# Optimization experiments

Measured on AMD Instinct MI355X. Metric: run time of the kernel, lower is better.

## Reference

```python
"""Hybrid bidirectional encoder layer (DEPTH layers) applied to two request batches with shared weights.

Inputs:  x_prompt (BATCH, SEQ, D_MODEL), x_sample (DEC_BATCH, DEC_SEQ, D_MODEL), parameters.
Outputs: (y_prompt (BATCH, SEQ, D_MODEL), y_sample (DEC_BATCH, DEC_SEQ, D_MODEL)).

Per layer:
  x = x + 1/2 SwiGLU_1(RMSNorm(x))                                  (macaron half-step FFN)
  h = RMSNorm(x); P = h @ W_in  -> [gMLP u|v, diff-attn q|k|v, branch gates]
  A = chunked spatial gating  u * (W_s RMSNorm(v) + b)  over 128-token chunks, 8 channel groups
  B = differential attention (QK-norm, T5 relative bias, learned lambda, per-head RMSNorm)
  x = x + W_o( sigmoid(g_a) * A W_pa + sigmoid(g_b) * B W_pb )
  x = x + 1/2 SwiGLU_2(RMSNorm(x))
  x = RMSNorm(x)                                                     (Conformer block-final norm)
"""
import math
import jax
import jax.numpy as jnp
from jax import lax

D_MODEL = 1024
BATCH = 16
SEQ = 2048
DEPTH = 1
DEC_BATCH = 4
DEC_SEQ = 4096

D_FF = 2816
CHUNK = 128
A_WIDTH = 512
A_GROUPS = 8
A_GROUP_DIM = A_WIDTH // A_GROUPS
B_HEADS = 4
HEAD_DIM = 64
B_QK = B_HEADS * 2 * HEAD_DIM
B_V = B_HEADS * 2 * HEAD_DIM
Q_BLOCK = 128
N_BUCKETS = 32
MAX_DISTANCE = 128
IN_COLS = 2 * A_WIDTH + 2 * B_QK + B_V + 2 * D_MODEL
EPS = 1e-6


def rms_norm(x, g):
    xf = x.astype(jnp.float32)
    y = xf * lax.rsqrt(jnp.mean(xf * xf, axis=-1, keepdims=True) + EPS)
    return (y * g.astype(jnp.float32)).astype(x.dtype)


def swiglu_ffn(x, w_in, w_out):
    gate, up = jnp.split(x @ w_in, 2, axis=-1)
    return (jax.nn.silu(gate) * up) @ w_out


def rel_position_bucket(rel):
    half = N_BUCKETS // 2
    max_exact = half // 2
    bucket = jnp.where(rel > 0, half, 0).astype(jnp.int32)
    n = jnp.abs(rel)
    nf = jnp.maximum(n, 1).astype(jnp.float32)
    large = max_exact + (jnp.log(nf / max_exact) / math.log(MAX_DISTANCE / max_exact)
                         * (half - max_exact)).astype(jnp.int32)
    large = jnp.minimum(large, half - 1)
    return bucket + jnp.where(n < max_exact, n, large)


def spatial_gating(u, v, norm_g, w_s, b_s):
    B, S, _ = v.shape
    vc = rms_norm(v, norm_g).reshape(B, S // CHUNK, CHUNK, A_GROUPS, A_GROUP_DIM)
    s = jnp.einsum('gts,bcsgd->bctgd', w_s, vc) + b_s.T[None, None, :, :, None]
    return u * s.reshape(B, S, A_WIDTH)


def diff_attention(q, k, v, lam, rel_bias):
    B, S, H, _, dh = q.shape
    nq = S // Q_BLOCK
    qb = jnp.moveaxis(q.reshape(B, nq, Q_BLOCK, H, 2, dh), 1, 0)
    kpos = jnp.arange(S, dtype=jnp.int32)

    def one_block(args):
        qblk, start = args
        logits = jnp.einsum('bqhcd,bkhcd->bhcqk', qblk, k,
                            preferred_element_type=jnp.float32)
        qpos = start + jnp.arange(Q_BLOCK, dtype=jnp.int32)
        bias = rel_bias[rel_position_bucket(kpos[None, :] - qpos[:, None])].astype(jnp.float32)
        logits = logits + jnp.transpose(bias, (2, 0, 1))[None, :, None]
        p = jax.nn.softmax(logits, axis=-1)
        w = p[:, :, 0] - lam * p[:, :, 1]
        return jnp.einsum('bhqk,bkhe->bqhe', w.astype(v.dtype), v)

    starts = jnp.arange(nq, dtype=jnp.int32) * Q_BLOCK
    out = lax.map(one_block, (qb, starts))
    return jnp.moveaxis(out, 0, 1).reshape(B, S, H, 2 * dh)


def encoder_layer(x, layer_idx, rel_bias, ffn1_norm, ffn1_w_in, ffn1_w_out, mix_norm, w_in,
                  gate_bias, sgu_norm, sgu_w, sgu_b, q_norm, k_norm, lambda_q1, lambda_k1,
                  lambda_q2, lambda_k2, diff_subln, w_proj_a, w_proj_b, w_out,
                  ffn2_norm, ffn2_w_in, ffn2_w_out, final_norm):
    B, S, _ = x.shape
    x = x + 0.5 * swiglu_ffn(rms_norm(x, ffn1_norm), ffn1_w_in, ffn1_w_out)

    h = rms_norm(x, mix_norm)
    proj = h @ w_in
    c0 = 2 * A_WIDTH
    c1 = c0 + B_QK
    c2 = c1 + B_QK
    c3 = c2 + B_V
    uv, q, k, v, g = jnp.split(proj, [c0, c1, c2, c3], axis=-1)

    u, va = jnp.split(jax.nn.gelu(uv), 2, axis=-1)
    a_out = spatial_gating(u, va, sgu_norm, sgu_w, sgu_b)

    q = rms_norm(q.reshape(B, S, B_HEADS, 2, HEAD_DIM), q_norm) * (HEAD_DIM ** -0.5)
    k = rms_norm(k.reshape(B, S, B_HEADS, 2, HEAD_DIM), k_norm)
    v = v.reshape(B, S, B_HEADS, 2 * HEAD_DIM)
    lambda_init = 0.8 - 0.6 * math.exp(-0.3 * layer_idx)
    lam = (jnp.exp(jnp.sum(lambda_q1.astype(jnp.float32) * lambda_k1.astype(jnp.float32)))
           - jnp.exp(jnp.sum(lambda_q2.astype(jnp.float32) * lambda_k2.astype(jnp.float32)))
           + lambda_init)
    b_out = diff_attention(q, k, v, lam, rel_bias)
    b_out = (rms_norm(b_out, diff_subln) * (1.0 - lambda_init)).reshape(B, S, B_V)

    gates = jax.nn.sigmoid((g + gate_bias).astype(jnp.float32)).astype(x.dtype)
    g_a, g_b = jnp.split(gates, 2, axis=-1)
    merged = g_a * (a_out @ w_proj_a) + g_b * (b_out @ w_proj_b)
    x = x + merged @ w_out

    x = x + 0.5 * swiglu_ffn(rms_norm(x, ffn2_norm), ffn2_w_in, ffn2_w_out)
    return rms_norm(x, final_norm)


def setup_inputs(seed: int = 0) -> dict:
    key = jax.random.key(seed)
    ks = iter(jax.random.split(key, 40))
    nrm = lambda shape, s: jax.random.normal(next(ks), shape, jnp.float32) * s
    gain = lambda shape: 1.0 + nrm(shape, 0.01)
    L = DEPTH
    return {
        "x_prompt": nrm((BATCH, SEQ, D_MODEL), 1.0),
        "x_sample": nrm((DEC_BATCH, DEC_SEQ, D_MODEL), 1.0),
        "rel_bias": nrm((N_BUCKETS, B_HEADS), 0.5),
        "ffn1_norm": gain((L, D_MODEL)),
        "ffn1_w_in": nrm((L, D_MODEL, 2 * D_FF), D_MODEL ** -0.5),
        "ffn1_w_out": nrm((L, D_FF, D_MODEL), D_FF ** -0.5),
        "mix_norm": gain((L, D_MODEL)),
        "w_in": nrm((L, D_MODEL, IN_COLS), D_MODEL ** -0.5),
        "gate_bias": nrm((L, 2 * D_MODEL), 0.02),
        "sgu_norm": gain((L, A_WIDTH)),
        "sgu_w": nrm((L, A_GROUPS, CHUNK, CHUNK), CHUNK ** -0.5),
        "sgu_b": 1.0 + nrm((L, A_GROUPS, CHUNK), 0.02),
        "q_norm": gain((L, HEAD_DIM)),
        "k_norm": gain((L, HEAD_DIM)),
        "lambda_q1": nrm((L, HEAD_DIM), 0.1),
        "lambda_k1": nrm((L, HEAD_DIM), 0.1),
        "lambda_q2": nrm((L, HEAD_DIM), 0.1),
        "lambda_k2": nrm((L, HEAD_DIM), 0.1),
        "diff_subln": gain((L, 2 * HEAD_DIM)),
        "w_proj_a": nrm((L, A_WIDTH, D_MODEL), A_WIDTH ** -0.5),
        "w_proj_b": nrm((L, B_V, D_MODEL), B_V ** -0.5),
        "w_out": nrm((L, D_MODEL, D_MODEL), D_MODEL ** -0.5),
        "ffn2_norm": gain((L, D_MODEL)),
        "ffn2_w_in": nrm((L, D_MODEL, 2 * D_FF), D_MODEL ** -0.5),
        "ffn2_w_out": nrm((L, D_FF, D_MODEL), D_FF ** -0.5),
        "final_norm": gain((L, D_MODEL)),
    }


def reference(x_prompt, x_sample, rel_bias, ffn1_norm, ffn1_w_in, ffn1_w_out, mix_norm, w_in,
              gate_bias, sgu_norm, sgu_w, sgu_b, q_norm, k_norm, lambda_q1, lambda_k1,
              lambda_q2, lambda_k2, diff_subln, w_proj_a, w_proj_b, w_out,
              ffn2_norm, ffn2_w_in, ffn2_w_out, final_norm):
    y_prompt = x_prompt
    y_sample = x_sample
    for l in range(DEPTH):
        layer_params = (ffn1_norm[l], ffn1_w_in[l], ffn1_w_out[l], mix_norm[l], w_in[l],
                        gate_bias[l], sgu_norm[l], sgu_w[l], sgu_b[l], q_norm[l], k_norm[l],
                        lambda_q1[l], lambda_k1[l], lambda_q2[l], lambda_k2[l], diff_subln[l],
                        w_proj_a[l], w_proj_b[l], w_out[l], ffn2_norm[l], ffn2_w_in[l],
                        ffn2_w_out[l], final_norm[l])
        y_prompt = encoder_layer(y_prompt, l, rel_bias, *layer_params)
        y_sample = encoder_layer(y_sample, l, rel_bias, *layer_params)
    return (y_prompt, y_sample)
```

## Files before the change

kernel.hip:

```cpp
#include <hip/hip_runtime.h>
#include <hip/hip_cooperative_groups.h>
#include <cstdio>
#include <cstdint>
namespace cg = cooperative_groups;

#define LAS __attribute__((address_space(3)))
typedef unsigned short bf16_t;
typedef short bf16x8 __attribute__((ext_vector_type(8)));
typedef short s16x4 __attribute__((ext_vector_type(4)));
typedef float f32x4 __attribute__((ext_vector_type(4)));
typedef float f32x2 __attribute__((ext_vector_type(2)));
typedef unsigned u32x4 __attribute__((ext_vector_type(4)));
typedef unsigned u32x2 __attribute__((ext_vector_type(2)));
typedef __bf16 bf16x2_t __attribute__((ext_vector_type(2)));

constexpr int DM = 1024, DFF = 2816, MP = 32768, MS = 16384, MT = MP + MS;
constexpr int NSEQ_P = 16, SEQ_P = 2048, NSEQ_S = 4, SEQ_S = 4096;
constexpr int NA1 = 2560, NG = 2048, NIN = NA1 + NG;
constexpr float EPS = 1e-6f;
constexpr float LOG2E = 1.4426950408889634f;
constexpr float QSCALE = 0.125f * LOG2E;

constexpr size_t MiB = 1u << 20;
constexpr size_t WS_STA = 0, WS_STV = 3 * MiB;
constexpr size_t WS_W1IN = 6 * MiB;
constexpr size_t WS_W1OUT = WS_W1IN + (size_t)5632 * 1024 * 2;
constexpr size_t WS_WIN = WS_W1OUT + (size_t)1024 * 2816 * 2;
constexpr size_t WS_WP = WS_WIN + (size_t)4608 * 1024 * 2;
constexpr size_t WS_WO = WS_WP + (size_t)1024 * 1024 * 2;
constexpr size_t WS_W2IN = WS_WO + (size_t)1024 * 1024 * 2;
constexpr size_t WS_W2OUT = WS_W2IN + (size_t)5632 * 1024 * 2;
constexpr size_t WS_SGUW = WS_W2OUT + (size_t)1024 * 2816 * 2;
constexpr size_t WS_R = 53 * MiB;
static_assert(WS_SGUW + 8 * 128 * 128 * 2 <= WS_R, "weights fit");
constexpr size_t WS_XB = WS_R;
constexpr size_t WS_MG = WS_R + 192 * MiB;
constexpr size_t WS_UQ = WS_R + 96 * MiB;
constexpr size_t WS_XB2 = WS_UQ;
constexpr size_t WS_VA = WS_R + 192 * MiB;
constexpr size_t WS_KB = WS_R + 240 * MiB;
constexpr size_t WS_VB = WS_R + 288 * MiB;
constexpr size_t WS_GA = WS_R + 192 * MiB;
constexpr size_t WS_GB = WS_R + 288 * MiB;
constexpr size_t WS_ACT = WS_R + 192 * MiB;
constexpr size_t WS_END = WS_ACT + (size_t)MT * DFF * 2;
constexpr size_t WS_CTL = WS_END, CTL_BYTES = 16384;
static_assert(WS_CTL + CTL_BYTES <= 512 * MiB, "workspace");
constexpr int MISC_OFF = 131072;

constexpr int LDS_BYTES = 147456;

__device__ __forceinline__ unsigned cvtpk(float lo, float hi) { f32x2 v = {lo, hi}; bf16x2_t b = __builtin_convertvector(v, bf16x2_t); return __builtin_bit_cast(unsigned, b); }
__device__ __forceinline__ float bflo(unsigned w) { return __uint_as_float(w << 16); }
__device__ __forceinline__ float bfhi(unsigned w) { return __uint_as_float(w & 0xffff0000u); }
__device__ __forceinline__ float fast_rcp(float x) { return __builtin_amdgcn_rcpf(x); }
__device__ __forceinline__ float fast_exp2(float x) { return __builtin_amdgcn_exp2f(x); }
__device__ __forceinline__ float sigmoidf_(float x) { return fast_rcp(1.0f + fast_exp2(-LOG2E * x)); }
__device__ __forceinline__ float siluf_(float x) { return x * sigmoidf_(x); }
__device__ __forceinline__ float gelu_tanh(float x) { const float z = x + 0.044715f * x * x * x; return x * fast_rcp(1.0f + fast_exp2((-2.0f * 0.7978845608028654f * LOG2E) * z)); }
__device__ __forceinline__ f32x4 exp2_4(f32x4 t) { return (f32x4){fast_exp2(t[0]), fast_exp2(t[1]), fast_exp2(t[2]), fast_exp2(t[3])}; }
__device__ __forceinline__ f32x4 rcp_4(f32x4 t) { return (f32x4){fast_rcp(t[0]), fast_rcp(t[1]), fast_rcp(t[2]), fast_rcp(t[3])}; }
__device__ __forceinline__ f32x4 sig_from_negl2(f32x4 t) { return rcp_4(exp2_4(t) + 1.0f); }
__device__ __forceinline__ u32x2 pack4(f32x4 v) { u32x2 w; w.x = cvtpk(v[0], v[1]); w.y = cvtpk(v[2], v[3]); return w; }
__device__ __forceinline__ float wave_sum(float v) {
#pragma unroll
    for (int o = 1; o < 64; o <<= 1) v += __shfl_xor(v, o);
    return v;
}
__device__ __forceinline__ float rstd_from(const float* st, int row, int np, float inv_dim) {
    float s = 0.f;
    if (np == 1) s = st[(size_t)row * 16];
    else { const f32x4* p = (const f32x4*)(st + (size_t)row * 16);
#pragma unroll 4
        for (int i = 0; i < np / 4; ++i) { const f32x4 v = p[i]; s += (v[0] + v[1]) + (v[2] + v[3]); } }
    return __builtin_amdgcn_rsqf(s * inv_dim + EPS);
}


__device__ __forceinline__ void rstd8(const float* st, int rbase, int fq, float inv_dim, float (&rs)[2][4]) {
    f32x4 v[2][4];
#pragma unroll
    for (int ai = 0; ai < 2; ++ai)
#pragma unroll
        for (int m = 0; m < 4; ++m) v[ai][m] = *(const f32x4*)(st + (size_t)(rbase + ai * 128 + m * 16) * 16 + 4 * fq);
#pragma unroll
    for (int ai = 0; ai < 2; ++ai)
#pragma unroll
        for (int m = 0; m < 4; ++m) { float q = (v[ai][m][0] + v[ai][m][1]) + (v[ai][m][2] + v[ai][m][3]); q += __shfl_xor(q, 16); q += __shfl_xor(q, 32); rs[ai][m] = __builtin_amdgcn_rsqf(q * inv_dim + EPS); }
}

namespace pg8 {
constexpr int BM = 256, BK = 64, HALF = 128, HTB = HALF * BK * 2, STAGE_BYTES = 8 * HTB, NXCD = 8, WGM = 8;
__host__ __device__ __forceinline__ int lds_byte(int r, int c) { const int st = (r >> 4) * 2 + (c >> 5), rr = r & 15, cc = c & 31, ob = rr * 64 + cc * 2; return st * 1024 + (ob ^ (((ob >> 9) & 1) << 5)); }
__host__ __device__ __forceinline__ void stage_rc(int b, int& R, int& C) { const int st = b / 1024, sb = b % 1024, swz = sb ^ (((sb >> 9) & 1) << 5); R = (st >> 1) * 16 + swz / 64; C = (st & 1) * 32 + (swz % 64) / 2; }
__host__ __device__ __forceinline__ int perm32(int rho) { const int n = rho >> 4, i = rho & 15; return 8 * (i >> 2) + 4 * n + (i & 3); }

struct Unit { int pm, pn; };
struct Gemm { const bf16_t* A; const bf16_t* Bt; int M, N, K; };

struct StaticOrder {
    int nM, nN, nwg, G, c;
    __device__ void init(int M, int N, int G_, int c_) { nM = M / BM; nN = N / BM; nwg = nM * nN; G = G_; c = c_; }
    __device__ bool next(int i, Unit& u) const {
        const long L = (long)i * G + c; if (L >= nwg) return false;
        int wgid = (int)L; { const int q = nwg / NXCD, r = nwg % NXCD, xcd = wgid % NXCD, off = wgid / NXCD; wgid = (xcd < r ? xcd * (q + 1) : r * (q + 1) + (xcd - r) * q) + off; }
        const int nig = WGM * nN, gid = wgid / nig, fm = gid * WGM, gsz = (nM - fm) < WGM ? (nM - fm) : WGM;
        u.pm = fm + ((wgid % nig) % gsz); u.pn = (wgid % nig) / gsz; return true;
    }
};

template <class Epi>
__device__ __forceinline__ void gemm_phase(LAS unsigned char* lds, const Gemm g, const StaticOrder& S, const Epi& E) {
    const int tid = threadIdx.x, wid = __builtin_amdgcn_readfirstlane(tid >> 6), lane = tid & 63, wr = wid >> 2, wc = wid & 3, fr = lane & 15, fq = lane >> 4;
    const int K = g.K, nt = K / BK;
    unsigned voffA[2], voffB[2];
#pragma unroll
    for (int i = 0; i < 2; ++i) { int R, C; stage_rc(tid * 16 + i * 8192, R, C); const int Rb = (R & ~31) + perm32(R & 31);
        voffA[i] = (unsigned)(R * K + C) * 2u; voffB[i] = (unsigned)(Rb * K + C) * 2u; }
    const size_t kstep = (size_t)(BK * 2);
    const size_t hstep = (size_t)HALF * K * 2;
    const size_t tstep = 2 * hstep;
    const unsigned ldsw = (unsigned)wid * 1024u;
    const int aoff = lds_byte(wr * 64 + fr, fq * 8), boff = lds_byte(wc * 32 + fr, fq * 8);
#define PG8_SA(b, h) (((b) * 2 + (h)) * HTB)
#define PG8_SB(b, h) ((4 + (b) * 2 + (h)) * HTB)
#define PG8_STAGE(bufoff, gbase, voff) do { _Pragma("unroll") for (int _i = 0; _i < 2; ++_i) \
        __builtin_amdgcn_global_load_lds((const unsigned*)((const char*)(gbase) + (voff)[_i]), (LAS unsigned*)(lds + (bufoff) + ldsw + _i * 8192), 16, 0, 0); } while (0)
#define PG8_LDA(dst, b, h) do { _Pragma("unroll") for (int m = 0; m < 4; ++m) _Pragma("unroll") for (int k = 0; k < 2; ++k) dst[m][k] = *(const LAS bf16x8*)(lds + PG8_SA(b, h) + aoff + m * 2048 + k * 1024); } while (0)
#define PG8_LDB(dst, b, h) do { _Pragma("unroll") for (int n = 0; n < 2; ++n) _Pragma("unroll") for (int k = 0; k < 2; ++k) dst[n][k] = *(const LAS bf16x8*)(lds + PG8_SB(b, h) + boff + n * 2048 + k * 1024); } while (0)
#define PG8_MMA(ai, bj, At, Bt) do { __builtin_amdgcn_s_setprio(1); _Pragma("unroll") for (int m = 0; m < 4; ++m) _Pragma("unroll") for (int n = 0; n < 2; ++n) _Pragma("unroll") for (int k = 0; k < 2; ++k) \
        acc[ai][bj][m][n] = __builtin_amdgcn_mfma_f32_16x16x32_bf16(Bt[n][k], At[m][k], acc[ai][bj][m][n], 0, 0, 0); __builtin_amdgcn_s_setprio(0); } while (0)
#define PG8_WAIT_V(n) asm volatile("s_waitcnt vmcnt(" #n ")" ::: "memory")
#define PG8_WAIT_L(n) asm volatile("s_waitcnt lgkmcnt(" #n ")" ::: "memory")
#define PG8_BAR __builtin_amdgcn_s_barrier()
#define PG8_SCHED __builtin_amdgcn_sched_barrier(0)
    Unit cur, nxt; int ui = 0;
    if (!S.next(0, cur)) return;
    f32x4 acc[2][2][4][2];
#pragma unroll
    for (int a = 0; a < 2; ++a)
#pragma unroll
        for (int b = 0; b < 2; ++b)
#pragma unroll
            for (int m = 0; m < 4; ++m)
#pragma unroll
                for (int n = 0; n < 2; ++n) acc[a][b][m][n] = (f32x4){0.f, 0.f, 0.f, 0.f};
    bf16x8 At[4][2], B0[2][2], B1[2][2];
    const char* cA = (const char*)g.A + (size_t)cur.pm * tstep; const char* cB = (const char*)g.Bt + (size_t)cur.pn * tstep;
    PG8_STAGE(PG8_SB(0, 0), cB, voffB); PG8_STAGE(PG8_SB(0, 1), cB + hstep, voffB); PG8_STAGE(PG8_SA(0, 0), cA, voffA); PG8_STAGE(PG8_SA(0, 1), cA + hstep, voffA);
    if (wr == 1) PG8_BAR;
    PG8_WAIT_V(2); PG8_BAR;
    PG8_STAGE(PG8_SB(1, 0), cB + kstep, voffB); PG8_STAGE(PG8_SA(1, 0), cA + kstep, voffA); PG8_STAGE(PG8_SB(1, 1), cB + hstep + kstep, voffB);
    PG8_WAIT_V(6); PG8_BAR;
    for (;;) {
        const bool has_next = S.next(ui + 1, nxt);
        const char* nA = has_next ? (const char*)g.A + (size_t)nxt.pm * tstep : cA; const char* nB = has_next ? (const char*)g.Bt + (size_t)nxt.pn * tstep : cB;
        for (int t = 0; t < nt; t += 2) {
            const bool last = (t == nt - 2);
            const char* a1 = cA + (size_t)(t + 1) * kstep;
            const char* a2 = last ? nA : cA + (size_t)(t + 2) * kstep; const char* b2 = last ? nB : cB + (size_t)(t + 2) * kstep;
            const char* a3 = a2 + kstep; const char* b3 = b2 + kstep;
            if constexpr (Epi::MIDK > 0) { if (t == Epi::MIDK) E.mid(acc, cur, wr, wc, fr, fq); }
            PG8_LDB(B0, 0, 0); PG8_LDB(B1, 0, 1); PG8_SCHED; PG8_LDA(At, 0, 0); PG8_STAGE(PG8_SA(1, 1), a1 + hstep, voffA);
            PG8_WAIT_V(8); PG8_WAIT_L(0); PG8_BAR; PG8_MMA(0, 0, At, B0); PG8_MMA(0, 1, At, B1); PG8_BAR; PG8_SCHED;
            PG8_LDA(At, 0, 1); PG8_STAGE(PG8_SB(0, 0), b2, voffB); PG8_STAGE(PG8_SB(0, 1), b2 + hstep, voffB); PG8_STAGE(PG8_SA(0, 0), a2, voffA);
            PG8_WAIT_V(8); PG8_WAIT_L(0); PG8_BAR; PG8_MMA(1, 0, At, B0); PG8_MMA(1, 1, At, B1); PG8_BAR; PG8_SCHED;
            PG8_LDB(B0, 1, 0); PG8_LDB(B1, 1, 1); PG8_SCHED; PG8_LDA(At, 1, 0); PG8_STAGE(PG8_SA(0, 1), a2 + hstep, voffA);
            PG8_WAIT_V(8); PG8_WAIT_L(0); PG8_BAR; PG8_MMA(0, 0, At, B0); PG8_MMA(0, 1, At, B1); PG8_BAR; PG8_SCHED;
            PG8_LDA(At, 1, 1); PG8_STAGE(PG8_SB(1, 0), b3, voffB); PG8_STAGE(PG8_SB(1, 1), b3 + hstep, voffB); PG8_STAGE(PG8_SA(1, 0), a3, voffA);
            PG8_WAIT_V(8); PG8_WAIT_L(0); PG8_BAR; PG8_MMA(1, 0, At, B0); PG8_MMA(1, 1, At, B1); PG8_BAR; PG8_SCHED;
        }
        if (wr == 0) PG8_BAR;
        E(acc, cur, wr, wc, fr, fq);
        if (!has_next) break;
#pragma unroll
        for (int a = 0; a < 2; ++a)
#pragma unroll
            for (int b = 0; b < 2; ++b)
#pragma unroll
                for (int m = 0; m < 4; ++m)
#pragma unroll
                    for (int n = 0; n < 2; ++n) acc[a][b][m][n] = (f32x4){0.f, 0.f, 0.f, 0.f};
        cur = nxt; cA = nA; cB = nB; ++ui;
        if (wr == 1) PG8_BAR;
    }
    PG8_WAIT_V(0);
    PG8_BAR;
#undef PG8_SA
#undef PG8_SB
#undef PG8_STAGE
#undef PG8_LDA
#undef PG8_LDB
#undef PG8_MMA
#undef PG8_WAIT_V
#undef PG8_WAIT_L
#undef PG8_BAR
#undef PG8_SCHED
}
}
using pg8::Unit;
typedef f32x4 Acc[2][2][4][2];
#define FENCE() asm volatile("" ::: "memory")

struct EpiSwiGLU {
    static constexpr int MIDK = 0;
    bf16_t* O; const float* st;
    __device__ __forceinline__ void mid(Acc&, const Unit&, int, int, int, int) const {}
    __device__ __forceinline__ void operator()(const Acc& acc, const Unit& u, int wr, int wc, int fr, int fq) const {
        const int col = u.pn * 128 + wc * 32 + fq * 8;
        float rsv[2][4]; rstd8(st, u.pm * 256 + wr * 64 + fr, fq, 1.0f / 1024.0f, rsv);
#pragma unroll
        for (int ai = 0; ai < 2; ++ai)
#pragma unroll
            for (int m = 0; m < 4; ++m) {
                const int r = u.pm * 256 + ai * 128 + wr * 64 + m * 16 + fr;
                const float rs = rsv[ai][m], nrs = -LOG2E * rs, irs2 = fast_rcp(rs * rs);
                u32x4 w;
#pragma unroll
                for (int n = 0; n < 2; ++n) {
                    const f32x4 ga = acc[ai][0][m][n], ua = acc[ai][1][m][n];
                    const f32x4 sg = rcp_4(exp2_4(ga * nrs) * irs2 + irs2);
                    const u32x2 pk = pack4((ga * ua) * sg);
                    if (n == 0) { w.x = pk.x; w.y = pk.y; } else { w.z = pk.x; w.w = pk.y; }
                }
                *(u32x4*)(O + (size_t)r * DFF + col) = w;
            }
    }
};

template <bool RES_BF16, bool OUT_F32>
struct EpiRes {
    static constexpr int MIDK = 0;
    const float* baseA; const float* baseB; const bf16_t* resb; float* out; bf16_t* xb; float* st; float scale;
    __device__ __forceinline__ void mid(Acc&, const Unit&, int, int, int, int) const {}
    __device__ __forceinline__ void operator()(const Acc& acc, const Unit& u, int wr, int wc, int fr, int fq) const {
        const int col = u.pn * 256 + wc * 32 + fq * 8;
        const int rb = u.pm * 256 + wr * 64 + fr;
        const float* bbase = RES_BF16 ? nullptr : (rb < MP ? baseA : baseB) + (size_t)rb * DM + col;
        const bf16_t* rbase = RES_BF16 ? resb + (size_t)rb * DM + col : nullptr;
        f32x4 pre[2][2][2]; u32x4 preb[2][2];
#pragma unroll
        for (int bj = 0; bj < 2; ++bj) {
            if constexpr (RES_BF16) preb[0][bj] = *(const u32x4*)(rbase + bj * 128);
            else { pre[0][bj][0] = *(const f32x4*)(bbase + bj * 128); pre[0][bj][1] = *(const f32x4*)(bbase + bj * 128 + 4); }
        }
#pragma unroll
        for (int i = 0; i < 8; ++i) {
            const int ai = i >> 2, m = i & 3, cb = i & 1, nb = cb ^ 1;
            if (i < 7) { const int ai2 = (i + 1) >> 2, m2 = (i + 1) & 3; const size_t ro = (size_t)(ai2 * 128 + m2 * 16) * DM;
#pragma unroll
                for (int bj = 0; bj < 2; ++bj) {
                    if constexpr (RES_BF16) preb[nb][bj] = *(const u32x4*)(rbase + ro + bj * 128);
                    else { pre[nb][bj][0] = *(const f32x4*)(bbase + ro + bj * 128); pre[nb][bj][1] = *(const f32x4*)(bbase + ro + bj * 128 + 4); }
                }
            }
            FENCE();
            const int r = rb + ai * 128 + m * 16;
            float q = 0.f;
#pragma unroll
            for (int bj = 0; bj < 2; ++bj) {
                f32x4 b0, b1;
                if constexpr (RES_BF16) { const u32x4 w = preb[cb][bj]; b0 = (f32x4){bflo(w.x), bfhi(w.x), bflo(w.y), bfhi(w.y)}; b1 = (f32x4){bflo(w.z), bfhi(w.z), bflo(w.w), bfhi(w.w)}; }
                else { b0 = pre[cb][bj][0]; b1 = pre[cb][bj][1]; }
                const f32x4 v0 = b0 + acc[ai][bj][m][0] * scale, v1 = b1 + acc[ai][bj][m][1] * scale;
                if constexpr (OUT_F32) { float* op = out + (size_t)r * DM + col + bj * 128; *(f32x4*)op = v0; *(f32x4*)(op + 4) = v1; }
                q += (v0[0] * v0[0] + v0[1] * v0[1]) + (v0[2] * v0[2] + v0[3] * v0[3]) + (v1[0] * v1[0] + v1[1] * v1[1]) + (v1[2] * v1[2] + v1[3] * v1[3]);
                if (xb) { u32x4 w; w.x = cvtpk(v0[0], v0[1]); w.y = cvtpk(v0[2], v0[3]); w.z = cvtpk(v1[0], v1[1]); w.w = cvtpk(v1[2], v1[3]);
                    *(u32x4*)(xb + (size_t)r * DM + col + bj * 128) = w; }
            }
            q += __shfl_xor(q, 16); q += __shfl_xor(q, 32);
            if (fq == 0) st[(size_t)r * 16 + u.pn * 4 + wc] = q;
            FENCE();
        }
    }
};

struct EpiMixA {
    static constexpr int MIDK = 0;
    bf16_t* UQ; bf16_t* VA; bf16_t* KB; bf16_t* VB; const float* st; float* stv; const float* qn; const float* kn;
    __device__ __forceinline__ void mid(Acc&, const Unit&, int, int, int, int) const {}
    __device__ __forceinline__ void operator()(const Acc& acc, const Unit& u, int wr, int wc, int fr, int fq) const {
        const int t = u.pn;
        if (t < 4 || t >= 8) {
            bf16_t* base; int pitch, c0; const bool act = t < 4;
            if (t < 2) { base = UQ; pitch = DM; c0 = 256 * t; } else if (t < 4) { base = VA; pitch = 512; c0 = 256 * (t - 2); } else { base = VB; pitch = 512; c0 = 256 * (t - 8); }
            const int col = c0 + wc * 32 + fq * 8;
            float rsv[2][4]; rstd8(st, u.pm * 256 + wr * 64 + fr, fq, 1.0f / 1024.0f, rsv);
#pragma unroll
            for (int ai = 0; ai < 2; ++ai)
#pragma unroll
                for (int m = 0; m < 4; ++m) {
                    const int r = u.pm * 256 + ai * 128 + wr * 64 + m * 16 + fr;
                    const float rs = rsv[ai][m], irs = fast_rcp(rs);
                    const float k1 = (-2.0f * 0.7978845608028654f * LOG2E) * rs, k3 = (-2.0f * 0.7978845608028654f * LOG2E * 0.044715f) * rs * rs * rs;
                    float q = 0.f;
#pragma unroll
                    for (int bj = 0; bj < 2; ++bj) {
                        u32x4 w;
#pragma unroll
                        for (int n = 0; n < 2; ++n) {
                            f32x4 v;
                            if (act) {
                                const f32x4 a = acc[ai][bj][m][n];
                                const f32x4 t = a * ((a * a) * k3 + k1);
                                v = a * rcp_4(exp2_4(t) * irs + irs);
                            } else v = acc[ai][bj][m][n] * rs;
                            if (t == 2 || t == 3) { const f32x4 v2 = v * v; q += (v2[0] + v2[1]) + (v2[2] + v2[3]); }
                            const u32x2 pk = pack4(v);
                            if (n == 0) { w.x = pk.x; w.y = pk.y; } else { w.z = pk.x; w.w = pk.y; }
                        }
                        *(u32x4*)(base + (size_t)r * pitch + col + bj * 128) = w;
                    }
                    if (t == 2 || t == 3) { q += __shfl_xor(q, 16); q += __shfl_xor(q, 32); if (fq == 0) stv[(size_t)r * 16 + (t - 2) * 4 + wc] = q; }
                }
        } else {
            const bool isq = t < 6;
            const float* gn = isq ? qn : kn; const float sc = isq ? QSCALE : 1.0f;
            f32x4 gv[2][2];
#pragma unroll
            for (int bj = 0; bj < 2; ++bj)
#pragma unroll
                for (int n = 0; n < 2; ++n) gv[bj][n] = *(const f32x4*)(gn + 32 * bj + 8 * fq + 4 * n) * sc;
            bf16_t* base = isq ? (UQ + 512 + 256 * (t - 4)) : (KB + 256 * (t - 6));
            const int pitch = isq ? DM : 512;
            const int col = wc * 64 + fq * 8;
            float rsv[2][4]; rstd8(st, u.pm * 256 + wr * 64 + fr, fq, 1.0f / 1024.0f, rsv);
#pragma unroll
            for (int ai = 0; ai < 2; ++ai)
#pragma unroll
                for (int m = 0; m < 4; ++m) {
                    const int r = u.pm * 256 + ai * 128 + wr * 64 + m * 16 + fr;
                    const float rs = rsv[ai][m];
                    f32x4 v[2][2]; float q = 0.f;
#pragma unroll
                    for (int bj = 0; bj < 2; ++bj)
#pragma unroll
                        for (int n = 0; n < 2; ++n) { v[bj][n] = acc[ai][bj][m][n] * rs; const f32x4 x = v[bj][n]; q += (x[0] * x[0] + x[1] * x[1]) + (x[2] * x[2] + x[3] * x[3]); }
                    q += __shfl_xor(q, 16); q += __shfl_xor(q, 32);
                    const float rq = __builtin_amdgcn_rsqf(q * (1.0f / 64.0f) + EPS);
#pragma unroll
                    for (int bj = 0; bj < 2; ++bj) {
                        const f32x4 a = v[bj][0] * gv[bj][0] * rq, b = v[bj][1] * gv[bj][1] * rq;
                        u32x4 w; w.x = cvtpk(a[0], a[1]); w.y = cvtpk(a[2], a[3]); w.z = cvtpk(b[0], b[1]); w.w = cvtpk(b[2], b[3]);
                        *(u32x4*)(base + (size_t)r * pitch + col + bj * 32) = w;
                    }
                }
        }
    }
};

struct EpiGate {
    static constexpr int MIDK = 0;
    bf16_t* GA; bf16_t* GB; const float* st; const float* gbias;
    __device__ __forceinline__ void mid(Acc&, const Unit&, int, int, int, int) const {}
    __device__ __forceinline__ void operator()(const Acc& acc, const Unit& u, int wr, int wc, int fr, int fq) const {
        bf16_t* base = u.pn < 4 ? GA : GB; const int col = (u.pn & 3) * 256 + wc * 32 + fq * 8;
        const float* bp = gbias + u.pn * 256 + wc * 32 + fq * 8;
        f32x4 bv[2][2];
#pragma unroll
        for (int bj = 0; bj < 2; ++bj)
#pragma unroll
            for (int n = 0; n < 2; ++n) bv[bj][n] = *(const f32x4*)(bp + bj * 128 + 4 * n) * (-LOG2E);
        float rsv[2][4]; rstd8(st, u.pm * 256 + wr * 64 + fr, fq, 1.0f / 1024.0f, rsv);
#pragma unroll
        for (int ai = 0; ai < 2; ++ai)
#pragma unroll
            for (int m = 0; m < 4; ++m) {
                const int r = u.pm * 256 + ai * 128 + wr * 64 + m * 16 + fr;
                const float nrs = -LOG2E * rsv[ai][m];
#pragma unroll
                for (int bj = 0; bj < 2; ++bj) {
                    const u32x2 p0 = pack4(sig_from_negl2(acc[ai][bj][m][0] * nrs + bv[bj][0])), p1 = pack4(sig_from_negl2(acc[ai][bj][m][1] * nrs + bv[bj][1]));
                    u32x4 w; w.x = p0.x; w.y = p0.y; w.z = p1.x; w.w = p1.y;
                    *(u32x4*)(base + (size_t)r * DM + col + bj * 128) = w;
                }
            }
    }
};

struct EpiMerge {
    static constexpr int MIDK = 8;
    const bf16_t* GA; const bf16_t* GB; bf16_t* MG;
    __device__ __forceinline__ void mid(Acc& acc, const Unit& u, int wr, int wc, int fr, int fq) const {
        int col = u.pn * 256 + wc * 32 + fq * 8, rb = u.pm * 256 + wr * 64 + fr;
        asm volatile("" : "+v"(col), "+v"(rb));
#pragma unroll
        for (int ai = 0; ai < 2; ++ai)
#pragma unroll
            for (int m = 0; m < 4; ++m) {
                const int r = rb + ai * 128 + m * 16;
#pragma unroll
                for (int bj = 0; bj < 2; ++bj) {
                    const u32x4 a = *(const u32x4*)(GA + (size_t)r * DM + col + bj * 128), b = *(const u32x4*)(GB + (size_t)r * DM + col + bj * 128);
                    f32x4 r0, r1;
                    r0[0] = bflo(a.x) * fast_rcp(bflo(b.x)); r0[1] = bfhi(a.x) * fast_rcp(bfhi(b.x)); r0[2] = bflo(a.y) * fast_rcp(bflo(b.y)); r0[3] = bfhi(a.y) * fast_rcp(bfhi(b.y));
                    r1[0] = bflo(a.z) * fast_rcp(bflo(b.z)); r1[1] = bfhi(a.z) * fast_rcp(bfhi(b.z)); r1[2] = bflo(a.w) * fast_rcp(bflo(b.w)); r1[3] = bfhi(a.w) * fast_rcp(bfhi(b.w));
                    acc[ai][bj][m][0] *= r0; acc[ai][bj][m][1] *= r1;
                }
                if (m & 1) FENCE();
            }
    }
    __device__ __forceinline__ void operator()(const Acc& acc, const Unit& u, int wr, int wc, int fr, int fq) const {
        const int col = u.pn * 256 + wc * 32 + fq * 8;
        u32x4 gb[2][4][2];
#pragma unroll
        for (int ai = 0; ai < 2; ++ai)
#pragma unroll
            for (int m = 0; m < 4; ++m)
#pragma unroll
                for (int bj = 0; bj < 2; ++bj) gb[ai][m][bj] = *(const u32x4*)(GB + (size_t)(u.pm * 256 + ai * 128 + wr * 64 + m * 16 + fr) * DM + col + bj * 128);
        FENCE();
#pragma unroll
        for (int ai = 0; ai < 2; ++ai)
#pragma unroll
            for (int m = 0; m < 4; ++m) {
                const int r = u.pm * 256 + ai * 128 + wr * 64 + m * 16 + fr;
#pragma unroll
                for (int bj = 0; bj < 2; ++bj) {
                    const u32x4 b = gb[ai][m][bj];
                    const f32x4 v0 = acc[ai][bj][m][0], v1 = acc[ai][bj][m][1];
                    u32x4 w; w.x = cvtpk(v0[0] * bflo(b.x), v0[1] * bfhi(b.x)); w.y = cvtpk(v0[2] * bflo(b.y), v0[3] * bfhi(b.y));
                    w.z = cvtpk(v1[0] * bflo(b.z), v1[1] * bfhi(b.z)); w.w = cvtpk(v1[2] * bflo(b.w), v1[3] * bfhi(b.w));
                    *(u32x4*)(MG + (size_t)r * DM + col + bj * 128) = w;
                }
                if (m & 1) FENCE();
            }
    }
};

struct Params { const float* in[26]; float* out; unsigned char* ws; int ph_lo, ph_hi; };

__device__ __forceinline__ void transpose_item(const float* W, int ldw, int k0, int srccol0, const float* gain, bf16_t* dst, int dpitch, int drow0, int dk0, LAS float* scr, int lane) {
    float tv[32];
#pragma unroll
    for (int i = 0; i < 32; ++i) { const int kk = 2 * i + (lane >> 5); tv[i] = W[(size_t)(k0 + kk) * ldw + srccol0 + (lane & 31)]; }
    if (gain) {
#pragma unroll
        for (int i = 0; i < 32; ++i) tv[i] *= gain[k0 + 2 * i + (lane >> 5)];
    }
#pragma unroll
    for (int i = 0; i < 32; ++i) { const int kk = 2 * i + (lane >> 5); scr[kk * 33 + (lane & 31)] = tv[i]; }
    asm volatile("s_waitcnt lgkmcnt(0)" ::: "memory");
    const int c = lane & 7;
#pragma unroll
    for (int j = 0; j < 4; ++j) { const int n = (lane >> 3) + 8 * j; const LAS float* s = scr + (8 * c) * 33 + n;
        u32x4 o; o.x = cvtpk(s[0 * 33], s[1 * 33]); o.y = cvtpk(s[2 * 33], s[3 * 33]); o.z = cvtpk(s[4 * 33], s[5 * 33]); o.w = cvtpk(s[6 * 33], s[7 * 33]);
        *(u32x4*)(dst + (size_t)(drow0 + n) * dpitch + dk0 + k0 + 8 * c) = o; }
    asm volatile("s_waitcnt lgkmcnt(0)" ::: "memory");
}
__device__ __forceinline__ int map_ffn_in(int n) { const int pn = n >> 8, p = n & 255; return p < 128 ? 128 * pn + p : DFF + 128 * pn + (p - 128); }
__device__ __forceinline__ int map_win(int n) { if (n < 1024 || n >= 2048) return n; const int pn = n >> 8, p = n & 255, bj = p >> 7, wc = (p & 127) >> 5, j = p & 31; return 256 * pn + 64 * wc + 32 * bj + j; }

__device__ __forceinline__ void prologue(const Params& P, LAS unsigned char* lds, int gw, int NGW, int wave, int lane) {
    unsigned char* ws = P.ws;
    LAS float* scr = (LAS float*)(lds + wave * 16384);
    constexpr int I_IN = 16 * 176, I_OUT = 44 * 32, I_WIN = 16 * 144, I_P = 8 * 32, I_O = 16 * 32;
    constexpr int NITEMS = 2 * I_IN + 2 * I_OUT + I_WIN + 2 * I_P + I_O;
    for (int it = gw; it < NITEMS; it += NGW) {
        int r = it;
        if (r < 2 * I_IN) { const int w = r / I_IN; r -= w * I_IN; const int kb = r / 176, nb = r % 176;
            transpose_item(P.in[w ? 23 : 4], 2 * DFF, 64 * kb, map_ffn_in(32 * nb), P.in[w ? 22 : 3], (bf16_t*)(ws + (w ? WS_W2IN : WS_W1IN)), 1024, 32 * nb, 0, scr, lane); continue; }
        r -= 2 * I_IN;
        if (r < 2 * I_OUT) { const int w = r / I_OUT; r -= w * I_OUT; const int kb = r / 32, nb = r % 32;
            transpose_item(P.in[w ? 24 : 5], DM, 64 * kb, 32 * nb, nullptr, (bf16_t*)(ws + (w ? WS_W2OUT : WS_W1OUT)), DFF, 32 * nb, 0, scr, lane); continue; }
        r -= 2 * I_OUT;
        if (r < I_WIN) { const int kb = r / 144, nb = r % 144;
            transpose_item(P.in[7], NIN, 64 * kb, map_win(32 * nb), P.in[6], (bf16_t*)(ws + WS_WIN), 1024, 32 * nb, 0, scr, lane); continue; }
        r -= I_WIN;
        if (r < 2 * I_P) { const int w = r / I_P; r -= w * I_P; const int kb = r / 32, nb = r % 32;
            transpose_item(P.in[w ? 20 : 19], DM, 64 * kb, 32 * nb, nullptr, (bf16_t*)(ws + WS_WP), 1024, 32 * nb, w ? 512 : 0, scr, lane); continue; }
        r -= 2 * I_P;
        { const int kb = r / 32, nb = r % 32; transpose_item(P.in[21], DM, 64 * kb, 32 * nb, nullptr, (bf16_t*)(ws + WS_WO), 1024, 32 * nb, 0, scr, lane); }
    }
    { bf16_t* d = (bf16_t*)(ws + WS_SGUW); const float* s = P.in[10];
      for (int i = gw * 64 + lane; i < 8 * 128 * 128; i += NGW * 64) { const int lo = i & 31, hi = i & ~31, f = lo >> 3, e = lo & 7; const int src = hi + (e < 4 ? 4 * f + e : 16 + 4 * f + e - 4);
          const unsigned w = cvtpk(s[src], 0.f); d[i] = (bf16_t)(w & 0xffffu); } }
    { bf16_t* xb = (bf16_t*)(ws + WS_XB); float* st = (float*)(ws + WS_STA);
      for (int m = gw; m < MT; m += 4 * NGW) {
          const float* xr[4]; int mr[4]; bool ok[4];
#pragma unroll
          for (int k = 0; k < 4; ++k) { const int mk = m + k * NGW; ok[k] = mk < MT; mr[k] = ok[k] ? mk : m; xr[k] = (mr[k] < MP ? P.in[0] + (size_t)mr[k] * DM : P.in[1] + (size_t)(mr[k] - MP) * DM); }
          f32x4 v[4][4];
#pragma unroll
          for (int k = 0; k < 4; ++k)
#pragma unroll
              for (int j = 0; j < 4; ++j) v[k][j] = ((const f32x4*)xr[k] + lane)[64 * j];
#pragma unroll
          for (int k = 0; k < 4; ++k) {
              float sq = 0.f;
#pragma unroll
              for (int j = 0; j < 4; ++j) sq += (v[k][j][0] * v[k][j][0] + v[k][j][1] * v[k][j][1]) + (v[k][j][2] * v[k][j][2] + v[k][j][3] * v[k][j][3]);
              sq = wave_sum(sq);
              if (ok[k]) {
                  u32x2* o = (u32x2*)(xb + (size_t)mr[k] * DM) + lane;
#pragma unroll
                  for (int j = 0; j < 4; ++j) { u32x2 w; w.x = cvtpk(v[k][j][0], v[k][j][1]); w.y = cvtpk(v[k][j][2], v[k][j][3]); o[64 * j] = w; }
                  if (lane < 4) { const f32x4 z = {lane == 0 ? sq : 0.f, 0.f, 0.f, 0.f}; *(f32x4*)(st + (size_t)mr[k] * 16 + 4 * lane) = z; }
              }
          }
      } }
}

constexpr int AT_TILE = 64 * 256;
constexpr int AT_K0 = 0, AT_V0 = 3 * AT_TILE, AT_TAB = 7 * AT_TILE;
static_assert(AT_TAB + 260 * 4 <= 131072, "attention LDS");

__device__ __forceinline__ int t5_bucket(int rel) {
    int b = rel > 0 ? 16 : 0; const int n = rel < 0 ? -rel : rel;
    if (n < 8) return b + n;
    const float nf = (float)n;
    int large = 8 + (int)(logf(nf / 8.0f) / 2.772588722239781f * 8.0f);
    large = large < 15 ? large : 15;
    return b + large;
}
#define AT_TR(dst, addr, OFF) asm volatile("ds_read_b64_tr_b16 %0, %1 offset:%2" : "=&v"(dst) : "v"(addr), "i"(OFF))

__device__ __forceinline__ void attn_pv(unsigned vaddr, const int (&vo)[8], const bf16x8 (&pf)[2][2], f32x4 (&o)[2][8], f32x4 (&ol)[2]) {
    s16x4 r[3][4];
#define AT_TR4(slot, d) do { const unsigned _a = vaddr + (unsigned)vo[d]; AT_TR(r[slot][0], _a, 0); AT_TR(r[slot][1], _a, 16 * 256); AT_TR(r[slot][2], _a, 32 * 256); AT_TR(r[slot][3], _a, 48 * 256); } while (0)
    AT_TR4(0, 0); AT_TR4(1, 1);
    { const bf16x8 ones = (bf16x8){0x3f80, 0x3f80, 0x3f80, 0x3f80, 0x3f80, 0x3f80, 0x3f80, 0x3f80};
#pragma unroll
      for (int c = 0; c < 2; ++c)
#pragma unroll
          for (int si = 0; si < 2; ++si) ol[c] = __builtin_amdgcn_mfma_f32_16x16x32_bf16(ones, pf[c][si], ol[c], 0, 0, 0); }
#pragma unroll
    for (int dt = 0; dt < 8; ++dt) {
        const int cb = dt % 3;
        if (dt < 6) { AT_TR4((dt + 2) % 3, dt + 2); asm volatile("s_waitcnt lgkmcnt(8)" : "+v"(r[cb][0]), "+v"(r[cb][1]), "+v"(r[cb][2]), "+v"(r[cb][3])); }
        else if (dt == 6) asm volatile("s_waitcnt lgkmcnt(4)" : "+v"(r[cb][0]), "+v"(r[cb][1]), "+v"(r[cb][2]), "+v"(r[cb][3]));
        else asm volatile("s_waitcnt lgkmcnt(0)" : "+v"(r[cb][0]), "+v"(r[cb][1]), "+v"(r[cb][2]), "+v"(r[cb][3]));
#pragma unroll
        for (int si = 0; si < 2; ++si) {
            const s16x4 lo = r[cb][2 * si], hi = r[cb][2 * si + 1];
// ... 394 lines not shown
```

Measured before the change: 2.792 ms.

## Prefetch RMSNorm row stats into LDS via async loads for GEMM epilogues

```diff
diff --git a/kernel.hip b/kernel.hip
--- a/kernel.hip
+++ b/kernel.hip
@@ -48,7 +48,8 @@
 static_assert(WS_CTL + CTL_BYTES <= 512 * MiB, "workspace");
 constexpr int MISC_OFF = 131072;
 
-constexpr int LDS_BYTES = 147456;
+constexpr int LDS_BYTES = 155648;
+constexpr int STAB_OFF = 131072 + 1024;
 
 __device__ __forceinline__ unsigned cvtpk(float lo, float hi) { f32x2 v = {lo, hi}; bf16x2_t b = __builtin_convertvector(v, bf16x2_t); return __builtin_bit_cast(unsigned, b); }
 __device__ __forceinline__ float bflo(unsigned w) { return __uint_as_float(w << 16); }
@@ -83,6 +84,19 @@
     for (int ai = 0; ai < 2; ++ai)
 #pragma unroll
         for (int m = 0; m < 4; ++m) v[ai][m] = *(const f32x4*)(st + (size_t)(rbase + ai * 128 + m * 16) * 16 + 4 * fq);
+#pragma unroll
+    for (int ai = 0; ai < 2; ++ai)
+#pragma unroll
+        for (int m = 0; m < 4; ++m) { float q = (v[ai][m][0] + v[ai][m][1]) + (v[ai][m][2] + v[ai][m][3]); q += __shfl_xor(q, 16); q += __shfl_xor(q, 32); rs[ai][m] = __builtin_amdgcn_rsqf(q * inv_dim + EPS); }
+}
+
+__device__ __forceinline__ void rstd8_lds(int rrel, int fq, float inv_dim, float (&rs)[2][4]) {
+    const LAS unsigned char* lds = (const LAS unsigned char*)0;
+    f32x4 v[2][4];
+#pragma unroll
+    for (int ai = 0; ai < 2; ++ai)
+#pragma unroll
+        for (int m = 0; m < 4; ++m) v[ai][m] = *(const LAS f32x4*)(lds + STAB_OFF + (rrel + ai * 128 + m * 16) * 64 + fq * 16);
 #pragma unroll
     for (int ai = 0; ai < 2; ++ai)
 #pragma unroll
@@ -147,6 +161,9 @@
                 for (int n = 0; n < 2; ++n) acc[a][b][m][n] = (f32x4){0.f, 0.f, 0.f, 0.f};
     bf16x8 At[4][2], B0[2][2], B1[2][2];
     const char* cA = (const char*)g.A + (size_t)cur.pm * tstep; const char* cB = (const char*)g.Bt + (size_t)cur.pn * tstep;
+#define PG8_STATS(pm_) do { if constexpr (Epi::STAB) { if (wr == 1) { const char* _sb = (const char*)E.st + (size_t)(pm_) * 16384 + (size_t)lane * 16; \
+        _Pragma("unroll") for (int _i = 0; _i < 4; ++_i) __builtin_amdgcn_global_load_lds((const unsigned*)(_sb + ((wid - 4) + 4 * _i) * 1024), (LAS unsigned*)(lds + STAB_OFF + ((wid - 4) + 4 * _i) * 1024), 16, 0, 0); } } } while (0)
+    PG8_STATS(cur.pm);
     PG8_STAGE(PG8_SB(0, 0), cB, voffB); PG8_STAGE(PG8_SB(0, 1), cB + hstep, voffB); PG8_STAGE(PG8_SA(0, 0), cA, voffA); PG8_STAGE(PG8_SA(0, 1), cA + hstep, voffA);
     if (wr == 1) PG8_BAR;
     PG8_WAIT_V(2); PG8_BAR;
@@ -183,9 +200,11 @@
                     for (int n = 0; n < 2; ++n) acc[a][b][m][n] = (f32x4){0.f, 0.f, 0.f, 0.f};
         cur = nxt; cA = nA; cB = nB; ++ui;
         if (wr == 1) PG8_BAR;
+        PG8_STATS(cur.pm);
     }
     PG8_WAIT_V(0);
     PG8_BAR;
+#undef PG8_STATS
 #undef PG8_SA
 #undef PG8_SB
 #undef PG8_STAGE
@@ -203,24 +222,24 @@
 #define FENCE() asm volatile("" ::: "memory")
 
 struct EpiSwiGLU {
-    static constexpr int MIDK = 0;
+    static constexpr int MIDK = 0; static constexpr bool STAB = true;
     bf16_t* O; const float* st;
     __device__ __forceinline__ void mid(Acc&, const Unit&, int, int, int, int) const {}
     __device__ __forceinline__ void operator()(const Acc& acc, const Unit& u, int wr, int wc, int fr, int fq) const {
         const int col = u.pn * 128 + wc * 32 + fq * 8;
-        float rsv[2][4]; rstd8(st, u.pm * 256 + wr * 64 + fr, fq, 1.0f / 1024.0f, rsv);
+        float rsv[2][4]; rstd8_lds(wr * 64 + fr, fq, 1.0f / 1024.0f, rsv);
 #pragma unroll
         for (int ai = 0; ai < 2; ++ai)
 #pragma unroll
             for (int m = 0; m < 4; ++m) {
                 const int r = u.pm * 256 + ai * 128 + wr * 64 + m * 16 + fr;
-                const float rs = rsv[ai][m], nrs = -LOG2E * rs, irs2 = fast_rcp(rs * rs);
+                const float rs = rsv[ai][m], nrs = -LOG2E * rs, rs2 = rs * rs;
                 u32x4 w;
 #pragma unroll
                 for (int n = 0; n < 2; ++n) {
                     const f32x4 ga = acc[ai][0][m][n], ua = acc[ai][1][m][n];
-                    const f32x4 sg = rcp_4(exp2_4(ga * nrs) * irs2 + irs2);
-                    const u32x2 pk = pack4((ga * ua) * sg);
+                    const f32x4 sg = sig_from_negl2(ga * nrs);
+                    const u32x2 pk = pack4((ga * ua) * rs2 * sg);
                     if (n == 0) { w.x = pk.x; w.y = pk.y; } else { w.z = pk.x; w.w = pk.y; }
                 }
                 *(u32x4*)(O + (size_t)r * DFF + col) = w;
@@ -230,7 +249,7 @@
 
 template <bool RES_BF16, bool OUT_F32>
 struct EpiRes {
-    static constexpr int MIDK = 0;
+    static constexpr int MIDK = 0; static constexpr bool STAB = false;
     const float* baseA; const float* baseB; const bf16_t* resb; float* out; bf16_t* xb; float* st; float scale;
     __device__ __forceinline__ void mid(Acc&, const Unit&, int, int, int, int) const {}
     __device__ __forceinline__ void operator()(const Acc& acc, const Unit& u, int wr, int wc, int fr, int fq) const {
@@ -276,7 +295,7 @@
 };
 
 struct EpiMixA {
-    static constexpr int MIDK = 0;
+    static constexpr int MIDK = 0; static constexpr bool STAB = true;
     bf16_t* UQ; bf16_t* VA; bf16_t* KB; bf16_t* VB; const float* st; float* stv; const float* qn; const float* kn;
     __device__ __forceinline__ void mid(Acc&, const Unit&, int, int, int, int) const {}
     __device__ __forceinline__ void operator()(const Acc& acc, const Unit& u, int wr, int wc, int fr, int fq) const {
@@ -285,26 +304,25 @@
             bf16_t* base; int pitch, c0; const bool act = t < 4;
             if (t < 2) { base = UQ; pitch = DM; c0 = 256 * t; } else if (t < 4) { base = VA; pitch = 512; c0 = 256 * (t - 2); } else { base = VB; pitch = 512; c0 = 256 * (t - 8); }
             const int col = c0 + wc * 32 + fq * 8;
-            float rsv[2][4]; rstd8(st, u.pm * 256 + wr * 64 + fr, fq, 1.0f / 1024.0f, rsv);
+            float rsv[2][4]; rstd8_lds(wr * 64 + fr, fq, 1.0f / 1024.0f, rsv);
 #pragma unroll
             for (int ai = 0; ai < 2; ++ai)
 #pragma unroll
                 for (int m = 0; m < 4; ++m) {
                     const int r = u.pm * 256 + ai * 128 + wr * 64 + m * 16 + fr;
-                    const float rs = rsv[ai][m], irs = fast_rcp(rs);
-                    const float k1 = (-2.0f * 0.7978845608028654f * LOG2E) * rs, k3 = (-2.0f * 0.7978845608028654f * LOG2E * 0.044715f) * rs * rs * rs;
+                    const float rs = rsv[ai][m];
                     float q = 0.f;
 #pragma unroll
                     for (int bj = 0; bj < 2; ++bj) {
                         u32x4 w;
 #pragma unroll
                         for (int n = 0; n < 2; ++n) {
-                            f32x4 v;
+                            f32x4 v = acc[ai][bj][m][n] * rs;
                             if (act) {
-                                const f32x4 a = acc[ai][bj][m][n];
-                                const f32x4 t = a * ((a * a) * k3 + k1);
-                                v = a * rcp_4(exp2_4(t) * irs + irs);
-                            } else v = acc[ai][bj][m][n] * rs;
+                                const f32x4 x2 = v * v;
+                                const f32x4 t = v * (x2 * (-2.0f * 0.7978845608028654f * LOG2E * 0.044715f) + (-2.0f * 0.7978845608028654f * LOG2E));
+                                v = v * sig_from_negl2(t);
+                            }
                             if (t == 2 || t == 3) { const f32x4 v2 = v * v; q += (v2[0] + v2[1]) + (v2[2] + v2[3]); }
                             const u32x2 pk = pack4(v);
                             if (n == 0) { w.x = pk.x; w.y = pk.y; } else { w.z = pk.x; w.w = pk.y; }
@@ -324,7 +342,7 @@
             bf16_t* base = isq ? (UQ + 512 + 256 * (t - 4)) : (KB + 256 * (t - 6));
             const int pitch = isq ? DM : 512;
             const int col = wc * 64 + fq * 8;
-            float rsv[2][4]; rstd8(st, u.pm * 256 + wr * 64 + fr, fq, 1.0f / 1024.0f, rsv);
+            float rsv[2][4]; rstd8_lds(wr * 64 + fr, fq, 1.0f / 1024.0f, rsv);
 #pragma unroll
             for (int ai = 0; ai < 2; ++ai)
 #pragma unroll
@@ -350,7 +368,7 @@
 };
 
 struct EpiGate {
-    static constexpr int MIDK = 0;
+    static constexpr int MIDK = 0; static constexpr bool STAB = true;
     bf16_t* GA; bf16_t* GB; const float* st; const float* gbias;
     __device__ __forceinline__ void mid(Acc&, const Unit&, int, int, int, int) const {}
     __device__ __forceinline__ void operator()(const Acc& acc, const Unit& u, int wr, int wc, int fr, int fq) const {
@@ -361,7 +379,7 @@
         for (int bj = 0; bj < 2; ++bj)
 #pragma unroll
             for (int n = 0; n < 2; ++n) bv[bj][n] = *(const f32x4*)(bp + bj * 128 + 4 * n) * (-LOG2E);
-        float rsv[2][4]; rstd8(st, u.pm * 256 + wr * 64 + fr, fq, 1.0f / 1024.0f, rsv);
+        float rsv[2][4]; rstd8_lds(wr * 64 + fr, fq, 1.0f / 1024.0f, rsv);
 #pragma unroll
         for (int ai = 0; ai < 2; ++ai)
 #pragma unroll
@@ -379,7 +397,7 @@
 };
 
 struct EpiMerge {
-    static constexpr int MIDK = 8;
+    static constexpr int MIDK = 8; static constexpr bool STAB = false;
     const bf16_t* GA; const bf16_t* GB; bf16_t* MG;
     __device__ __forceinline__ void mid(Acc& acc, const Unit& u, int wr, int wc, int fr, int fq) const {
         int col = u.pn * 256 + wc * 32 + fq * 8, rb = u.pm * 256 + wr * 64 + fr;
```

After: 2.775 ms. Within noise of the previous version (-0.6%).
